# Kernel optimization log

Measured on AMD Instinct MI355X. Metric: run time of the kernel, lower is better.

## Reference

```python
"""One inference step of a hybrid diffusion / flow-matching backbone (interleaved short-conv / chunked-gMLP / MLA trunk, context as an un-noised prefix).

Inputs:
  x_prompt  (BATCH, SEQ, D_MODEL)          context tokens of new requests (group i)
  x_sample  (DEC_BATCH, DEC_SEQ, D_MODEL)  noisy latent tokens, flattened GRID_W-wide grid (group ii)
  cache_ckv (DEC_BATCH, N_MLA_LAYERS, PAST_LEN, KV_RANK)  cached normalised compressed context KV latents
  cache_kpe (DEC_BATCH, N_MLA_LAYERS, PAST_LEN, QK_ROPE)  cached decoupled context keys (un-rotated: context has no position)
  c         (DEC_BATCH, D_MODEL)  conditioning vectors of the latent requests
  c_ctx     (D_MODEL,)            learned constant conditioning vector of context tokens
  followed by the weights.
Output tuple (y_prompt, y_sample, new_ckv, new_kpe):
  y_prompt (BATCH, SEQ, D_MODEL)
  y_sample (DEC_BATCH, DEC_SEQ, D_MODEL)
  new_ckv  (BATCH, N_MLA_LAYERS, SEQ, KV_RANK)
  new_kpe  (BATCH, N_MLA_LAYERS, SEQ, QK_ROPE)
Layer i uses token mixer i % 3 (0: short gated conv, 1: chunked gMLP, 2: multi-head latent attention), followed by a squared-ReLU MLP.
"""
import jax, jax.numpy as jnp
from jax import lax

D_MODEL = 2048
BATCH = 32
SEQ = 256
DEPTH = 4
DEC_BATCH = 4
DEC_SEQ = 2048
PAST_LEN = 512

GRID_W = 64
N_MIXERS = 3
N_CONV_LAYERS = (DEPTH + 2) // 3
N_GMLP_LAYERS = (DEPTH + 1) // 3
N_MLA_LAYERS = DEPTH // 3
CONV_WIDTH = 3
CHUNK = 128
GMLP_WIDTH = D_MODEL
GMLP_GROUPS = 16
GMLP_GROUP_DIM = GMLP_WIDTH // GMLP_GROUPS
N_HEADS = 16
QK_NOPE = 128
QK_ROPE = 64
V_DIM = 128
Q_RANK = 512
KV_RANK = 512
ROPE_THETA = 10000.0
D_FF = 4 * D_MODEL
N_MOD = 6
EPS = 1e-6
Q_BLOCK = 128


def rms_norm(x, g):
    x32 = x.astype(jnp.float32)
    y = x32 * lax.rsqrt(jnp.mean(x32 * x32, axis=-1, keepdims=True) + EPS)
    return (y * g.astype(jnp.float32)).astype(x.dtype)


def modulate(h, shift, scale):
    return h * (1 + scale) + shift


def short_conv_mixer(h, w_in, w_conv, w_out):
    L = h.shape[1]
    bg, cg, hv = jnp.split(h @ w_in, 3, axis=-1)
    pad = CONV_WIDTH // 2
    zp = jnp.pad(cg * hv, ((0, 0), (pad, CONV_WIDTH - 1 - pad), (0, 0)))
    conv = sum(zp[:, k:k + L] * w_conv[k] for k in range(CONV_WIDTH))
    return (bg * conv) @ w_out


def chunk_gmlp_mixer(h, w_in, g_v, w_s, b_s, w_out):
    Bn, L, _ = h.shape
    u, v = jnp.split(h @ w_in, 2, axis=-1)
    v = rms_norm(v, g_v).reshape(Bn, L // CHUNK, CHUNK, GMLP_GROUPS, GMLP_GROUP_DIM)
    v = jnp.einsum('gpq,bnqgd->bnpgd', w_s, v) + b_s.T[:, :, None]
    return (u * v.reshape(Bn, L, GMLP_WIDTH)) @ w_out


def rope_tables(L):
    n_rows = L // GRID_W
    rows = jnp.broadcast_to(jnp.arange(n_rows)[:, None], (n_rows, GRID_W)).reshape(-1)
    cols = jnp.broadcast_to(jnp.arange(GRID_W)[None, :], (n_rows, GRID_W)).reshape(-1)
    nf = QK_ROPE // 4
    inv = 1.0 / (ROPE_THETA ** (jnp.arange(nf, dtype=jnp.float32) / nf))
    ang_r = rows.astype(jnp.float32)[:, None] * inv
    ang_c = cols.astype(jnp.float32)[:, None] * inv
    return (jnp.cos(ang_r), jnp.sin(ang_r), jnp.cos(ang_c), jnp.sin(ang_c))


def rotate(x, cos, sin):
    x1, x2 = jnp.split(x, 2, axis=-1)
    return jnp.concatenate([x1 * cos - x2 * sin, x1 * sin + x2 * cos], axis=-1)


def apply_rope_2d(x, tables):
    cr, sr, cc, sc = [t.reshape((t.shape[0],) + (1,) * (x.ndim - 3) + (t.shape[1],)).astype(x.dtype) for t in tables]
    xr, xc = jnp.split(x, 2, axis=-1)
    return jnp.concatenate([rotate(xr, cr, sr), rotate(xc, cc, sc)], axis=-1)


def mla_project(h, w_q_a, g_q, w_q_b, w_kv_a, g_kv):
    Bn, L, _ = h.shape
    q = (rms_norm(h @ w_q_a, g_q) @ w_q_b).reshape(Bn, L, N_HEADS, QK_NOPE + QK_ROPE)
    kv = h @ w_kv_a
    ckv = rms_norm(kv[..., :KV_RANK], g_kv)
    kpe = kv[..., KV_RANK:]
    return q[..., :QK_NOPE], q[..., QK_NOPE:], ckv, kpe


def mla_attend(q_nope, q_pe, ckv, kpe, w_kv_b, w_o):
    Bn, Lq = q_nope.shape[:2]
    Lk = ckv.shape[1]
    kv = (ckv @ w_kv_b).reshape(Bn, Lk, N_HEADS, QK_NOPE + V_DIM)
    k_nope, v = kv[..., :QK_NOPE], kv[..., QK_NOPE:]
    nb = Lq // Q_BLOCK
    scale = (QK_NOPE + QK_ROPE) ** -0.5

    def to_blocks(t):
        return jnp.moveaxis(t.reshape((Bn, nb, Q_BLOCK) + t.shape[2:]), 1, 0)

    def block(args):
        qn, qp = args
        s = jnp.einsum('bqhd,bkhd->bhqk', qn, k_nope) + jnp.einsum('bqhr,bkr->bhqk', qp, kpe)
        p = jax.nn.softmax(s.astype(jnp.float32) * scale, axis=-1).astype(v.dtype)
        return jnp.einsum('bhqk,bkhd->bqhd', p, v)

    o = lax.map(block, (to_blocks(q_nope), to_blocks(q_pe)))
    o = jnp.moveaxis(o, 0, 1).reshape(Bn, Lq, N_HEADS * V_DIM)
    return o @ w_o


def sq_relu_mlp(h, w1, w2):
    return jnp.square(jax.nn.relu(h @ w1)) @ w2


def setup_inputs(seed: int = 0) -> dict:
    key = jax.random.key(seed)
    ks = iter(jax.random.split(key, 32))

    def nrm(shape, scale=1.0):
        return jax.random.normal(next(ks), shape, jnp.float32) * scale

    D = D_MODEL
    return {
        'x_prompt': nrm((BATCH, SEQ, D)),
        'x_sample': nrm((DEC_BATCH, DEC_SEQ, D)),
        'cache_ckv': nrm((DEC_BATCH, N_MLA_LAYERS, PAST_LEN, KV_RANK)),
        'cache_kpe': nrm((DEC_BATCH, N_MLA_LAYERS, PAST_LEN, QK_ROPE)),
        'c': nrm((DEC_BATCH, D)),
        'c_ctx': nrm((D,)),
        'ada_w': nrm((DEPTH, D, N_MOD * D), 0.5 * D ** -0.5),
        'ada_b': nrm((DEPTH, N_MOD * D), 0.02),
        'norm1': 1.0 + nrm((DEPTH, D), 0.02),
        'norm2': 1.0 + nrm((DEPTH, D), 0.02),
        'conv_w_in': nrm((N_CONV_LAYERS, D, 3 * D), D ** -0.5),
        'conv_w': nrm((N_CONV_LAYERS, CONV_WIDTH, D), 0.5),
        'conv_w_out': nrm((N_CONV_LAYERS, D, D), D ** -0.5),
        'gmlp_w_in': nrm((N_GMLP_LAYERS, D, 2 * GMLP_WIDTH), D ** -0.5),
        'gmlp_g_v': 1.0 + nrm((N_GMLP_LAYERS, GMLP_WIDTH), 0.02),
        'gmlp_w_s': nrm((N_GMLP_LAYERS, GMLP_GROUPS, CHUNK, CHUNK), CHUNK ** -0.5),
        'gmlp_b_s': 1.0 + nrm((N_GMLP_LAYERS, GMLP_GROUPS, CHUNK), 0.1),
        'gmlp_w_out': nrm((N_GMLP_LAYERS, GMLP_WIDTH, D), GMLP_WIDTH ** -0.5),
        'mla_w_q_a': nrm((N_MLA_LAYERS, D, Q_RANK), D ** -0.5),
        'mla_g_q': 1.0 + nrm((N_MLA_LAYERS, Q_RANK), 0.02),
        'mla_w_q_b': nrm((N_MLA_LAYERS, Q_RANK, N_HEADS * (QK_NOPE + QK_ROPE)), Q_RANK ** -0.5),
        'mla_w_kv_a': nrm((N_MLA_LAYERS, D, KV_RANK + QK_ROPE), D ** -0.5),
        'mla_g_kv': 1.0 + nrm((N_MLA_LAYERS, KV_RANK), 0.02),
        'mla_w_kv_b': nrm((N_MLA_LAYERS, KV_RANK, N_HEADS * (QK_NOPE + V_DIM)), KV_RANK ** -0.5),
        'mla_w_o': nrm((N_MLA_LAYERS, N_HEADS * V_DIM, D), (N_HEADS * V_DIM) ** -0.5),
        'mlp_w1': nrm((DEPTH, D, D_FF), D ** -0.5),
        'mlp_w2': nrm((DEPTH, D_FF, D), 0.7 * D_FF ** -0.5),
        'final_norm': 1.0 + nrm((D,), 0.02),
    }


def reference(x_prompt, x_sample, cache_ckv, cache_kpe, c, c_ctx, ada_w, ada_b, norm1, norm2,
              conv_w_in, conv_w, conv_w_out, gmlp_w_in, gmlp_g_v, gmlp_w_s, gmlp_b_s, gmlp_w_out,
              mla_w_q_a, mla_g_q, mla_w_q_b, mla_w_kv_a, mla_g_kv, mla_w_kv_b, mla_w_o,
              mlp_w1, mlp_w2, final_norm):
    rope = rope_tables(x_sample.shape[1])
    xp, xs = x_prompt, x_sample
    new_ckv, new_kpe = [], []
    for i in range(DEPTH):
        mod_p = (jax.nn.silu(c_ctx) @ ada_w[i] + ada_b[i])[None, None, :]
        mod_s = (jax.nn.silu(c) @ ada_w[i] + ada_b[i])[:, None, :]
        sh1p, sc1p, g1p, sh2p, sc2p, g2p = jnp.split(mod_p, N_MOD, axis=-1)
        sh1s, sc1s, g1s, sh2s, sc2s, g2s = jnp.split(mod_s, N_MOD, axis=-1)
        hp = modulate(rms_norm(xp, norm1[i]), sh1p, sc1p)
        hs = modulate(rms_norm(xs, norm1[i]), sh1s, sc1s)
        kind, j = i % N_MIXERS, i // N_MIXERS
        if kind == 0:
            yp = short_conv_mixer(hp, conv_w_in[j], conv_w[j], conv_w_out[j])
            ys = short_conv_mixer(hs, conv_w_in[j], conv_w[j], conv_w_out[j])
        elif kind == 1:
            yp = chunk_gmlp_mixer(hp, gmlp_w_in[j], gmlp_g_v[j], gmlp_w_s[j], gmlp_b_s[j], gmlp_w_out[j])
            ys = chunk_gmlp_mixer(hs, gmlp_w_in[j], gmlp_g_v[j], gmlp_w_s[j], gmlp_b_s[j], gmlp_w_out[j])
        else:
            qn_p, qp_p, ckv_p, kpe_p = mla_project(hp, mla_w_q_a[j], mla_g_q[j], mla_w_q_b[j], mla_w_kv_a[j], mla_g_kv[j])
            yp = mla_attend(qn_p, qp_p, ckv_p, kpe_p, mla_w_kv_b[j], mla_w_o[j])
            new_ckv.append(ckv_p)
            new_kpe.append(kpe_p)
            qn_s, qp_s, ckv_s, kpe_s = mla_project(hs, mla_w_q_a[j], mla_g_q[j], mla_w_q_b[j], mla_w_kv_a[j], mla_g_kv[j])
            qp_s = apply_rope_2d(qp_s, rope)
            kpe_s = apply_rope_2d(kpe_s, rope)
            ckv_all = jnp.concatenate([cache_ckv[:, j], ckv_s], axis=1)
            kpe_all = jnp.concatenate([cache_kpe[:, j], kpe_s], axis=1)
            ys = mla_attend(qn_s, qp_s, ckv_all, kpe_all, mla_w_kv_b[j], mla_w_o[j])
        xp = xp + g1p * yp
        xs = xs + g1s * ys
        hp = modulate(rms_norm(xp, norm2[i]), sh2p, sc2p)
        hs = modulate(rms_norm(xs, norm2[i]), sh2s, sc2s)
        xp = xp + g2p * sq_relu_mlp(hp, mlp_w1[i], mlp_w2[i])
        xs = xs + g2s * sq_relu_mlp(hs, mlp_w1[i], mlp_w2[i])
    y_prompt = rms_norm(xp, final_norm)
    y_sample = rms_norm(xs, final_norm)
    return (y_prompt, y_sample, jnp.stack(new_ckv, axis=1), jnp.stack(new_kpe, axis=1))
```

## Files before the change

### kernel.hip

```cpp
#include <hip/hip_runtime.h>
#include <cstdio>
#include <cstdint>
namespace pg8 {
#define PG8_LAS __attribute__((address_space(3)))
typedef unsigned short bf16_t;
typedef short bf16x8 __attribute__((ext_vector_type(8)));
typedef float f32x4 __attribute__((ext_vector_type(4)));
typedef unsigned u32x4 __attribute__((ext_vector_type(4)));
constexpr int BM = 256, BK = 64, HALF = 128, HTB = HALF * BK * 2  , STAGE_BYTES = 8 * HTB, NXCD = 8, WGM = 8;

__host__ __device__ __forceinline__ int lds_byte(int r, int c) { const int st = (r >> 4) * 2 + (c >> 5), rr = r & 15, cc = c & 31, ob = rr * 64 + cc * 2; return st * 1024 + (ob ^ (((ob >> 9) & 1) << 5)); }
__host__ __device__ __forceinline__ void stage_rc(int b, int& R, int& C) { const int st = b / 1024, sb = b % 1024, swz = sb ^ (((sb >> 9) & 1) << 5); R = (st >> 1) * 16 + swz / 64; C = (st & 1) * 32 + (swz % 64) / 2; }
__host__ __device__ __forceinline__ int perm32(int rho) { const int n = rho >> 4, i = rho & 15; return 8 * (i >> 2) + 4 * n + (i & 3); }

struct Unit { int pm, pn; };
struct Gemm { const bf16_t* A; const bf16_t* Bt; int M, N, K; };

struct StaticOrder {
    int nM, nN, nwg, G, c;
    __host__ __device__ void init(int M, int N, int G_, int c_) { nM = M / BM; nN = N / BM; nwg = nM * nN; G = G_; c = c_; }
    __host__ __device__ bool next(int i, Unit& u) const {
        const long L = (long)i * G + c; if (L >= nwg) return false;
        int wgid = (int)L; { const int q = nwg / NXCD, r = nwg % NXCD, xcd = wgid % NXCD, off = wgid / NXCD; wgid = (xcd < r ? xcd * (q + 1) : r * (q + 1) + (xcd - r) * q) + off; }
        const int nig = WGM * nN, gid = wgid / nig, fm = gid * WGM, gsz = (nM - fm) < WGM ? (nM - fm) : WGM;
        u.pm = fm + ((wgid % nig) % gsz); u.pn = (wgid % nig) / gsz; return true;
    }
    __device__ __forceinline__ void a_ready(const Unit&) const {}
    __device__ __forceinline__ void done(const Unit&) const {}
};
__device__ __forceinline__ unsigned cvt_pk_bf16(float lo, float hi) { unsigned r; asm volatile("v_cvt_pk_bf16_f32 %0, %1, %2" : "=v"(r) : "v"(lo), "v"(hi)); return r; }
__device__ __forceinline__ int cond_of_tile(int pm) { return pm < 32 ? 0 : 1 + ((pm - 32) >> 3); }

struct EpiBf16 {
    static constexpr bool PERM = true, AFTER_DRAIN = false;
    bf16_t* O; int ldc; int act;
    __device__ __forceinline__ void operator()(const f32x4 (&acc)[2][2][4][2], const Unit& u, int wr, int wc, int fr, int fq) const {
        const int row0 = u.pm * BM + wr * 64 + fr, col0 = u.pn * BM + wc * 32 + 8 * fq;
        const f32x4 z4 = (f32x4){0.f, 0.f, 0.f, 0.f};
#pragma unroll
        for (int ai = 0; ai < 2; ++ai)
#pragma unroll
            for (int m = 0; m < 4; ++m) { bf16_t* rowp = O + (size_t)(row0 + ai * HALF + m * 16) * ldc + col0;
#pragma unroll
                for (int bj = 0; bj < 2; ++bj) { f32x4 v0 = acc[ai][bj][m][0], v1 = acc[ai][bj][m][1];
                    if (act) { v0 = __builtin_elementwise_max(v0, z4); v1 = __builtin_elementwise_max(v1, z4); v0 = v0 * v0; v1 = v1 * v1; }
                    u32x4 w; w.x = cvt_pk_bf16(v0[0], v0[1]); w.y = cvt_pk_bf16(v0[2], v0[3]); w.z = cvt_pk_bf16(v1[0], v1[1]); w.w = cvt_pk_bf16(v1[2], v1[3]);
                    *(u32x4*)(rowp + bj * HALF) = w; } }
    }
};
struct EpiRes {
    static constexpr bool PERM = false, AFTER_DRAIN = false;
    float* X; const float* gate; int ldx; int gstride;
    __device__ __forceinline__ void operator()(const f32x4 (&acc)[2][2][4][2], const Unit& u, int wr, int wc, int fr, int fq) const {
        const float* g = gate + (size_t)cond_of_tile(u.pm) * gstride;
        const int row0 = u.pm * BM + wr * 64 + fr, col0 = u.pn * BM + wc * 32 + 4 * fq;
        f32x4 gv[2][2];
#pragma unroll
        for (int bj = 0; bj < 2; ++bj)
#pragma unroll
            for (int n = 0; n < 2; ++n) gv[bj][n] = *(const f32x4*)(g + col0 + bj * HALF + n * 16);
#pragma unroll
        for (int ai = 0; ai < 2; ++ai)
#pragma unroll
            for (int m = 0; m < 4; ++m) { float* rowp = X + (size_t)(row0 + ai * HALF + m * 16) * ldx + col0;
#pragma unroll
                for (int bj = 0; bj < 2; ++bj)
#pragma unroll
                    for (int n = 0; n < 2; ++n) { f32x4* p = (f32x4*)(rowp + bj * HALF + n * 16); const f32x4 old = *p; *p = old + gv[bj][n] * acc[ai][bj][m][n]; }
                asm volatile("" ::: "memory"); }
    }
};

template <class Epi, class Sched, bool ALIGN_EPI = false, bool SP2 = false>
__device__ __forceinline__ void gemm_phase(PG8_LAS unsigned char* lds, const Gemm g, const Sched& S, const Epi& E) {
    int tid_l = threadIdx.x; asm volatile("" : "+v"(tid_l));
    const int tid = tid_l, wid = __builtin_amdgcn_readfirstlane(tid >> 6), lane = tid & 63, wr = wid >> 2, wc = wid & 3, fr = lane & 15, fq = lane >> 4;
    const int K = g.K, nt = K / BK;
    unsigned voffA[2], voffB[2];
#pragma unroll
    for (int i = 0; i < 2; ++i) { int R, C; stage_rc(tid * 16 + i * 8192, R, C); const int Rb = Epi::PERM ? ((R & ~31) + perm32(R & 31)) : R;
        voffA[i] = (unsigned)(R * K + C) * 2u; voffB[i] = (unsigned)(Rb * K + C) * 2u; }
    const size_t kstep = (size_t)(BK * 2);
    const size_t hstep = (size_t)HALF * K * 2;
    const size_t tstep = 2 * hstep;
    const unsigned ldsw = (unsigned)wid * 1024u;
    const int aoff = lds_byte(wr * 64 + fr, fq * 8), boff = lds_byte(wc * 32 + fr, fq * 8);
#define PG8_SA(b, h) (((b) * 2 + (h)) * HTB)
#define PG8_SB(b, h) ((4 + (b) * 2 + (h)) * HTB)
#define PG8_STAGE(bufoff, gbase, voff) do { _Pragma("unroll") for (int _i = 0; _i < 2; ++_i) \
        __builtin_amdgcn_global_load_lds((const unsigned*)((const char*)(gbase) + (voff)[_i]), (PG8_LAS unsigned*)(lds + (bufoff) + ldsw + _i * 8192), 16, 0, 0); } while (0)
#define PG8_LDA(dst, b, h) do { _Pragma("unroll") for (int m = 0; m < 4; ++m) _Pragma("unroll") for (int k = 0; k < 2; ++k) dst[m][k] = *(const PG8_LAS bf16x8*)(lds + PG8_SA(b, h) + aoff + m * 2048 + k * 1024); } while (0)
#define PG8_LDB(dst, b, h) do { _Pragma("unroll") for (int n = 0; n < 2; ++n) _Pragma("unroll") for (int k = 0; k < 2; ++k) dst[n][k] = *(const PG8_LAS bf16x8*)(lds + PG8_SB(b, h) + boff + n * 2048 + k * 1024); } while (0)
// ... 21 lines not shown
        PG8_STAGE(PG8_SB(0, 0), cB, voffB); PG8_STAGE(PG8_SB(0, 1), cB + hstep, voffB); PG8_STAGE(PG8_SA(0, 0), cA, voffA); PG8_STAGE(PG8_SA(0, 1), cA + hstep, voffA);
        if (wr == 1) PG8_BAR;
        PG8_WAIT_V(2); PG8_BAR;
        PG8_STAGE(PG8_SB(1, 0), cB + kstep, voffB); PG8_STAGE(PG8_SA(1, 0), cA + kstep, voffA); PG8_STAGE(PG8_SB(1, 1), cB + hstep + kstep, voffB);
        PG8_WAIT_V(6); PG8_BAR;
    } else {
        PG8_STAGE(PG8_SB(0, 0), cB, voffB); PG8_STAGE(PG8_SA(0, 0), cA, voffA); PG8_STAGE(PG8_SB(0, 1), cB + hstep, voffB); PG8_STAGE(PG8_SA(0, 1), cA + hstep, voffA);
        if (wr == 1) PG8_BAR;
        PG8_WAIT_V(4); PG8_BAR;
        PG8_STAGE(PG8_SB(1, 0), cB + kstep, voffB); PG8_STAGE(PG8_SA(1, 0), cA + kstep, voffA); PG8_STAGE(PG8_SB(1, 1), cB + hstep + kstep, voffB);
        PG8_WAIT_V(6); PG8_BAR;
    }
    for (;;) {
        const bool has_next = S.next(ui + 1, nxt);
        const char* nA = has_next ? (const char*)g.A + (size_t)nxt.pm * tstep : cA; const char* nB = has_next ? (const char*)g.Bt + (size_t)nxt.pn * tstep : cB;
        for (int t = 0; t < nt; t += 2) {
            const bool last = (t == nt - 2);
            const char* a1 = cA + (size_t)(t + 1) * kstep;
            const char* a2 = last ? nA : cA + (size_t)(t + 2) * kstep; const char* b2 = last ? nB : cB + (size_t)(t + 2) * kstep;
            const char* a3 = a2 + kstep; const char* b3 = b2 + kstep;
            if (last && has_next) S.a_ready(nxt);
            if constexpr (SP2) {
            PG8_LDB(B0, 0, 0); PG8_LDB(B1, 0, 1); PG8_SCHED; PG8_LDA(At, 0, 0); PG8_STAGE(PG8_SA(1, 1), a1 + hstep, voffA);
            PG8_WAIT_V(8); PG8_WAIT_L(0); PG8_BAR; PG8_MMA(0, 0, At, B0); PG8_MMA(0, 1, At, B1); PG8_BAR; PG8_SCHED;
            PG8_LDA(At, 0, 1); PG8_STAGE(PG8_SB(0, 0), b2, voffB); PG8_STAGE(PG8_SB(0, 1), b2 + hstep, voffB); PG8_STAGE(PG8_SA(0, 0), a2, voffA);
            PG8_WAIT_V(8); PG8_WAIT_L(0); PG8_BAR; PG8_MMA(1, 0, At, B0); PG8_MMA(1, 1, At, B1); PG8_BAR; PG8_SCHED;
            PG8_LDB(B0, 1, 0); PG8_LDB(B1, 1, 1); PG8_SCHED; PG8_LDA(At, 1, 0); PG8_STAGE(PG8_SA(0, 1), a2 + hstep, voffA);
            PG8_WAIT_V(8); PG8_WAIT_L(0); PG8_BAR; PG8_MMA(0, 0, At, B0); PG8_MMA(0, 1, At, B1); PG8_BAR; PG8_SCHED;
            PG8_LDA(At, 1, 1); PG8_STAGE(PG8_SB(1, 0), b3, voffB); PG8_STAGE(PG8_SB(1, 1), b3 + hstep, voffB); PG8_STAGE(PG8_SA(1, 0), a3, voffA);
            PG8_WAIT_V(8); PG8_WAIT_L(0); PG8_BAR; PG8_MMA(1, 0, At, B0); PG8_MMA(1, 1, At, B1); PG8_BAR; PG8_SCHED;
            } else {
            PG8_LDB(B0, 0, 0); PG8_SCHED; PG8_LDA(At, 0, 0); PG8_STAGE(PG8_SA(1, 1), a1 + hstep, voffA);
            PG8_WAIT_L(8); PG8_BAR; PG8_WAIT_L(0); PG8_MMA(0, 0, At, B0); PG8_BAR; PG8_SCHED;
            PG8_LDB(B1, 0, 1); PG8_STAGE(PG8_SB(0, 0), b2, voffB);
// ... 214 lines not shown
constexpr size_t WS_MODP = 2 * MiB;
constexpr size_t WS_WS = 17 * MiB;
constexpr size_t WS_MLA_A = 18 * MiB;
constexpr size_t WS_QB = 23 * MiB, WS_KVB = 26 * MiB, WS_WO = 30 * MiB;
constexpr size_t WS_GIN = 38 * MiB, WS_GOUT = 54 * MiB;
constexpr size_t WS_COUT = 62 * MiB, WS_CIN = 78 * MiB;
constexpr size_t WS_W1 = 126 * MiB, WS_W2 = 254 * MiB;
constexpr size_t WS_X = 382 * MiB;
constexpr size_t WS_H = 510 * MiB;
constexpr size_t WS_A2 = 574 * MiB;
constexpr size_t WS_BIG = 638 * MiB;
constexpr size_t WS_ABF = WS_BIG, WS_Q = WS_BIG + 40 * MiB, WS_QAN = WS_BIG + 136 * MiB, WS_CKV = WS_BIG + 152 * MiB, WS_KPE = WS_BIG + 170 * MiB;
constexpr size_t WS_KV = 894 * MiB;
constexpr size_t WS_END = 1038 * MiB;
static_assert(WS_ROPE + 64 * 16 * 2 * 4 <= WS_MODP && WS_MODP + (size_t)KS_MOD * NLAYER * 5 * MODROW * 4 <= WS_WS && WS_KPE + (size_t)NKVROWS * 64 * 2 <= WS_KV, "d_ws map");
constexpr int CW_BAR = 1024;
constexpr size_t OUT_Y = 0, OUT_CKV = (size_t)NTOK * DM, OUT_KPE = OUT_CKV + (size_t)NPROMPT * 512, OUT_END = OUT_KPE + (size_t)NPROMPT * 64;

constexpr int RING_OFF = 0, RING_BYTES = 131072;
constexpr int MISC_OFF = RING_BYTES;
constexpr int LDS_BYTES = 147456;
static_assert(att::LDS_BYTES <= RING_BYTES, "attention LDS");

#define GAS __attribute__((address_space(1)))
#define LAS __attribute__((address_space(3)))
typedef unsigned short bf16;
typedef unsigned v4u __attribute__((ext_vector_type(4)));
typedef unsigned v2u __attribute__((ext_vector_type(2)));
typedef float f32x4 __attribute__((ext_vector_type(4)));
typedef short bf16x8 __attribute__((ext_vector_type(8)));
#define LDS_WAIT() asm volatile("s_waitcnt lgkmcnt(0)" ::: "memory")
// ... 193 lines not shown
        float v = P.ada_b[L * MODROW + j];
#pragma unroll
        for (int ks = 0; ks < KS_MOD; ++ks) v += modp[((size_t)(ks * NLAYER + L) * 5 + cd) * MODROW + j];
        if (slot == 1) v = P.norm1[L * DM + cidx] * (1.f + v);
        if (slot == 4) v = P.norm2[L * DM + cidx] * (1.f + v);
        modf[i] = v; }
    float* rope = (float*)(P.ws + WS_ROPE);
    for (int i = gtid; i < 64 * 16; i += NT) { const int pos = i >> 4, j = i & 15;
        double inv = 1.0; for (int q = 0; q < j; ++q) inv *= 0.56234132519034908039;
        const float ang = (float)pos * (float)inv; double sn, cs; sincos_d((double)ang, sn, cs);
        rope[2 * i] = (float)cs; rope[2 * i + 1] = (float)sn; }
}

__device__ __forceinline__ void norm_phase(int L, int which, bool first) {
    const Ctx C = make_ctx(); const Ptrs P = make_ptrs(); const int gw = C.gw, NGW = C.NGW, lane = C.lane;
    const float* modf = (const float*)(P.ws + WS_MODF); float* X = (float*)(P.ws + WS_X); bf16* H = (bf16*)(P.ws + WS_H);
    for (int r0 = gw * 8; r0 < NTOK; r0 += NGW * 8) {
        const int cd = cond_of_row(r0);
        const f32x4* wp = (const f32x4*)(modf + ((size_t)(L * 5 + cd) * 6 + (which ? 4 : 1)) * DM) + lane;
        const f32x4* sp = (const f32x4*)(modf + ((size_t)(L * 5 + cd) * 6 + (which ? 3 : 0)) * DM) + lane;
        f32x4 wv[8], sv[8];
#pragma unroll
        for (int j = 0; j < 8; ++j) { wv[j] = wp[64 * j]; sv[j] = sp[64 * j]; }
        for (int rr = 0; rr < 8; ++rr) { const int row = r0 + rr;
            const float* src = first ? (row < NPROMPT ? P.xp + (size_t)row * DM : P.xs + (size_t)(row - NPROMPT) * DM) : X + (size_t)row * DM;
            const f32x4* xr = (const f32x4*)src + lane;
            f32x4 v[8]; float ss = 0.f;
#pragma unroll
            for (int j = 0; j < 8; ++j) { v[j] = xr[64 * j]; ss += (v[j][0] * v[j][0] + v[j][1] * v[j][1]) + (v[j][2] * v[j][2] + v[j][3] * v[j][3]); }
            const float rstd = 1.0f / sqrtf(wave_sum(ss) * (1.f / DM) + EPS);
            if (first) { f32x4* xo = (f32x4*)(X + (size_t)row * DM) + lane;
#pragma unroll
                for (int j = 0; j < 8; ++j) xo[64 * j] = v[j]; }
            v2u* ho = (v2u*)(H + (size_t)row * DM) + lane;
#pragma unroll
            for (int j = 0; j < 8; ++j) { const f32x4 h = v[j] * rstd * wv[j] + sv[j]; v2u o; o.x = pk2(h[0], h[1]); o.y = pk2(h[2], h[3]); ho[64 * j] = o; }
        }
    }
}
__device__ __forceinline__ void final_norm_phase() {
    const Ctx C = make_ctx(); const Ptrs P = make_ptrs(); const int gw = C.gw, NGW = C.NGW, lane = C.lane;
    const float* X = (const float*)(P.ws + WS_X);
    f32x4 wv[8];
#pragma unroll
    for (int j = 0; j < 8; ++j) wv[j] = ((const f32x4*)P.final_norm)[lane + 64 * j];
    for (int row = gw; row < NTOK; row += NGW) {
        const f32x4* xr = (const f32x4*)(X + (size_t)row * DM) + lane;
        f32x4 v[8]; float ss = 0.f;
#pragma unroll
        for (int j = 0; j < 8; ++j) { v[j] = xr[64 * j]; ss += (v[j][0] * v[j][0] + v[j][1] * v[j][1]) + (v[j][2] * v[j][2] + v[j][3] * v[j][3]); }
        const float rstd = 1.0f / sqrtf(wave_sum(ss) * (1.f / DM) + EPS);
        f32x4* yo = (f32x4*)(P.out + OUT_Y + (size_t)row * DM) + lane;
#pragma unroll
        for (int j = 0; j < 8; ++j) yo[64 * j] = v[j] * rstd * wv[j];
    }
}

__device__ __forceinline__ void conv_elem_phase(int jl) {
    const Ctx C = make_ctx(); const Ptrs P = make_ptrs(); const int gw = C.gw, NGW = C.NGW, lane = C.lane;
    const bf16* U = (const bf16*)(P.ws + WS_BIG); bf16* A2 = (bf16*)(P.ws + WS_A2); const float* cw = P.conv_w + (size_t)jl * 3 * DM;
    for (int item = gw; item < (NTOK / 16) * 4; item += NGW) {
        const int s = item >> 2, cb = item & 3, r0 = s * 16, c = cb * 512 + lane * 8;
        const int seqlen = r0 < NPROMPT ? 256 : SEQ_S, t0 = r0 & (seqlen - 1);
        float w0[8], w1[8], w2[8], zp[8], zc[8], zn[8];
#pragma unroll
        for (int e = 0; e < 8; ++e) { w0[e] = cw[c + e]; w1[e] = cw[DM + c + e]; w2[e] = cw[2 * DM + c + e]; }
#define CONV_Z(dst, row) do { const bf16* up = U + (size_t)(row) * 6144 + c; const bf16x8 cg = *(const bf16x8*)(up + DM), hv = *(const bf16x8*)(up + 2 * DM); \
        _Pragma("unroll") for (int e = 0; e < 8; ++e) dst[e] = bf2f(cg[e]) * bf2f(hv[e]); } while (0)
        if (t0 == 0) {
// ... 97 lines not shown
}

__device__ __forceinline__ void attn_phase(LAS unsigned char* lds) {
    const Ctx C = make_ctx(); const Ptrs P = make_ptrs(); const int G = C.G, c = C.bx;
    const bf16* Q = (const bf16*)(P.ws + WS_Q); const bf16* KV = (const bf16*)(P.ws + WS_KV); const bf16* KPE = (const bf16*)(P.ws + WS_KPE); bf16* O = (bf16*)(P.ws + WS_A2); const float* rope = (const float*)(P.ws + WS_ROPE);
    for (int id = c; id < 1024; id += G) {
        int h, qrow0, kvrow0, nkeys, rp, t0;
        if (id < 512) { const int x = id & 7, y = id >> 3, qb = y & 7, bh = x + 8 * (y >> 3), b = bh >> 4; h = bh & 15;
            qrow0 = NPROMPT + b * SEQ_S + qb * 256; kvrow0 = NPROMPT + b * LKS; nkeys = LKS; rp = 1; t0 = qb * 256; }
        else { const int i2 = id - 512, b = i2 >> 4; h = i2 & 15; qrow0 = b * 256; kvrow0 = b * 256; nkeys = 256; rp = 0; t0 = 0; }
        att::attn_unit(lds, Q + (size_t)qrow0 * att::LDQ + h * 192, KV + (size_t)kvrow0 * att::LDKV + h * 256, KPE + (size_t)kvrow0 * 64,
                       O + (size_t)qrow0 * att::LDO + h * 128, nkeys, rp, t0, rope);
    }
}

#ifndef EN_P0
#define EN_P0 1
#endif
#ifndef EN_NORM
#define EN_NORM 1
#endif
#ifndef EN_G1
#define EN_G1 1
#endif
#ifndef EN_THIN
#define EN_THIN 1
#endif
#ifndef EN_QKV
#define EN_QKV 1
#endif
// ... 10 lines not shown
#define EN_W2 1
#endif
constexpr int N_PHASE_IDS = 2 + 9 * NLAYER + 1;
__global__ void __launch_bounds__(NWAVES * 64, 2) mk_fwd(Args args) {
    extern __shared__ __attribute__((aligned(16))) unsigned char lds_raw[];
    LAS unsigned char* lds = (LAS unsigned char*)lds_raw;
    const int tid = threadIdx.x;
    unsigned char* ws0 = args.ws;
    if (tid < 4) ((LAS unsigned*)(lds + MISC_OFF))[tid] = 0u;
    __syncthreads();
    XcdBarrier bar = xcd_barrier_post((unsigned*)(ws0 + WS_CTL) + CW_BAR, (volatile LAS unsigned*)(lds + MISC_OFF));
    const int lo = args.ph_lo, hi = args.ph_hi; const bool fused = (hi - lo) > 1;
#define PH(id) (lo <= (id) && (id) < hi)
#define SEAM() do { if (fused) xcd_barrier(bar); } while (0)

    if (EN_P0 && PH(0)) { p0a_phase(lds); SEAM(); }
    if (EN_P0 && PH(1)) { p0b_phase(); SEAM(); }

    for (int L = 0; L < NLAYER; ++L) {
        const int kind = L % 3, jl = L / 3, pb = 2 + 9 * L;
        if (EN_NORM && PH(pb + 0)) { norm_phase(L, 0, L == 0); SEAM(); }
        if (EN_G1 && PH(pb + 1)) {
            const Ctx C = make_ctx(); const Ptrs P = make_ptrs(); unsigned char* ws = P.ws; const int G = C.G, bx = C.bx; const float* modf = (const float*)(ws + WS_MODF); (void)modf;
            const bf16* Bt = kind == 0 ? (const bf16*)(ws + WS_CIN) + (size_t)jl * 6144 * DM : kind == 1 ? (const bf16*)(ws + WS_GIN) : (const bf16*)(ws + WS_MLA_A);
            const int N = kind == 0 ? 6144 : kind == 1 ? 4096 : 1280;
            pg8::Gemm g{(const bf16*)(ws + WS_H), Bt, NTOK, N, DM}; pg8::StaticOrder S; S.init(NTOK, N, G, bx);
            pg8::EpiBf16 E{(bf16*)(ws + WS_BIG), N, 0};
            pg8::gemm_phase<pg8::EpiBf16, pg8::StaticOrder, true, true>(lds + RING_OFF, g, S, E);
            SEAM(); }
        if (EN_THIN && PH(pb + 2)) {
            if (kind == 0) conv_elem_phase(jl);
            else if (kind == 1) gmlp_spatial_phase(lds + RING_OFF);
            else mla_thin_phase();
            SEAM(); }
        if (kind == 2) {
            if (EN_QKV && PH(pb + 3)) {
                const Ctx C = make_ctx(); const Ptrs P = make_ptrs(); unsigned char* ws = P.ws; const int G = C.G, bx = C.bx; const float* modf = (const float*)(ws + WS_MODF); (void)modf;
                { pg8::Gemm g{(const bf16*)(ws + WS_QAN), (const bf16*)(ws + WS_QB), NTOK, 3072, 512}; pg8::StaticOrder S; S.init(NTOK, 3072, G, bx);
                  pg8::EpiBf16 E{(bf16*)(ws + WS_Q), 3072, 0};
                  pg8::gemm_phase<pg8::EpiBf16, pg8::StaticOrder, true, true>(lds + RING_OFF, g, S, E); }
                { pg8::Gemm g{(const bf16*)(ws + WS_CKV), (const bf16*)(ws + WS_KVB), NKVROWS, 4096, 512}; pg8::StaticOrder S; S.init(NKVROWS, 4096, G, bx);
                  pg8::EpiBf16 E{(bf16*)(ws + WS_KV), 4096, 0};
                  pg8::gemm_phase<pg8::EpiBf16, pg8::StaticOrder, true, true>(lds + RING_OFF, g, S, E); }
                SEAM(); }
            if (EN_ATT && PH(pb + 4)) { attn_phase(lds + RING_OFF); SEAM(); }
        }
        if (EN_G2 && PH(pb + 5)) {
            const Ctx C = make_ctx(); const Ptrs P = make_ptrs(); unsigned char* ws = P.ws; const int G = C.G, bx = C.bx; const float* modf = (const float*)(ws + WS_MODF); (void)modf;
            const bf16* Bt = kind == 0 ? (const bf16*)(ws + WS_COUT) + (size_t)jl * DM * DM : kind == 1 ? (const bf16*)(ws + WS_GOUT) : (const bf16*)(ws + WS_WO);
            pg8::Gemm g{(const bf16*)(ws + WS_A2), Bt, NTOK, DM, DM}; pg8::StaticOrder S; S.init(NTOK, DM, G, bx);
            pg8::EpiRes E{(float*)(ws + WS_X), modf + (size_t)L * 5 * MODROW + 2 * DM, DM, MODROW};
            pg8::gemm_phase<pg8::EpiRes, pg8::StaticOrder, true, true>(lds + RING_OFF, g, S, E);
            SEAM(); }
        if (EN_NORM && PH(pb + 6)) { norm_phase(L, 1, false); SEAM(); }
        if (EN_W1 && PH(pb + 7)) {
            const Ctx C = make_ctx(); const Ptrs P = make_ptrs(); unsigned char* ws = P.ws; const int G = C.G, bx = C.bx; const float* modf = (const float*)(ws + WS_MODF); (void)modf;
            pg8::Gemm g{(const bf16*)(ws + WS_H), (const bf16*)(ws + WS_W1) + (size_t)L * DFF * DM, NTOK, DFF, DM}; pg8::StaticOrder S; S.init(NTOK, DFF, G, bx);
            pg8::EpiBf16 E{(bf16*)(ws + WS_BIG), DFF, 1};
            pg8::gemm_phase<pg8::EpiBf16, pg8::StaticOrder, true, true>(lds + RING_OFF, g, S, E);
            SEAM(); }
        if (EN_W2 && PH(pb + 8)) {
            const Ctx C = make_ctx(); const Ptrs P = make_ptrs(); unsigned char* ws = P.ws; const int G = C.G, bx = C.bx; const float* modf = (const float*)(ws + WS_MODF); (void)modf;
            pg8::Gemm g{(const bf16*)(ws + WS_BIG), (const bf16*)(ws + WS_W2) + (size_t)L * DM * DFF, NTOK, DM, DFF}; pg8::StaticOrder S; S.init(NTOK, DM, G, bx);
            pg8::EpiRes E{(float*)(ws + WS_X), modf + (size_t)L * 5 * MODROW + 5 * DM, DM, MODROW};
            pg8::gemm_phase<pg8::EpiRes, pg8::StaticOrder, true, true>(lds + RING_OFF, g, S, E);
            SEAM(); }
    }
    if (EN_NORM && PH(N_PHASE_IDS - 1)) final_norm_phase();
#undef PH
#undef SEAM
}

extern "C" void kernel_launch(void* const* d_in, const int* in_sizes, int n_in, void* d_out, int out_size, void* d_ws, size_t ws_size, hipStream_t stream) {
    static int grid = 0;
    if (grid == 0) {
        if (n_in != 28 || in_sizes[0] != NPROMPT * DM || (size_t)out_size != OUT_END || ws_size < WS_END) {
            fprintf(stderr, "kernel_launch: built for 28 inputs, out of %zu floats, >= %zu bytes of workspace; got n_in %d, in0 %d, out %d, ws %zu; nothing launched\n", (size_t)OUT_END, (size_t)WS_END, n_in, n_in > 0 ? in_sizes[0] : -1, out_size, ws_size); grid = -1; return; }
        int dev = 0, cus = 0, per_cu = 0;
        if (hipGetDevice(&dev) != hipSuccess || hipDeviceGetAttribute(&cus, hipDeviceAttributeMultiprocessorCount, dev) != hipSuccess) { fprintf(stderr, "kernel_launch: device query failed\n"); grid = -1; return; }
        if (hipFuncSetAttribute((const void*)mk_fwd, hipFuncAttributeMaxDynamicSharedMemorySize, LDS_BYTES) != hipSuccess) { fprintf(stderr, "kernel_launch: hipFuncSetAttribute failed\n"); grid = -1; return; }
        if (hipOccupancyMaxActiveBlocksPerMultiprocessor(&per_cu, (const void*)mk_fwd, NWAVES * 64, LDS_BYTES) != hipSuccess || per_cu < 1)
// ... 23 lines not shown
```

Measured before the change: 6.739 ms.

## Store residual stream in bf16 and add phase/K repetition probe knobs

Changes the residual stream X in workspace from fp32 to bf16. The residual-add GEMM epilogue now reads packed bf16, adds the gated product and writes bf16, and the norm phases read bf16 rows with 8-element vector loads. This halves the residual read/write traffic in the norm phases and in the G2/W2 epilogues, at the cost of rounding the residual to bf16 after every layer, which reduces precision. It also adds compile-time REP_*/KREP_* knobs that repeat phases or K loops for timing experiments (all default to 1), and raises the CW_BAR constant.

After: 6.428 ms. -4.6%, faster.

```diff
diff --git a/kernel.hip b/kernel.hip
--- a/kernel.hip
+++ b/kernel.hip
@@ -14,7 +14,7 @@
 __host__ __device__ __forceinline__ int perm32(int rho) { const int n = rho >> 4, i = rho & 15; return 8 * (i >> 2) + 4 * n + (i & 3); }
 
 struct Unit { int pm, pn; };
-struct Gemm { const bf16_t* A; const bf16_t* Bt; int M, N, K; };
+struct Gemm { const bf16_t* A; const bf16_t* Bt; int M, N, K, krep; };
 
 struct StaticOrder {
     int nM, nN, nwg, G, c;
@@ -33,7 +33,7 @@
 
 struct EpiBf16 {
     static constexpr bool PERM = true, AFTER_DRAIN = false;
-    bf16_t* O; int ldc; int act;
+    bf16_t* O; int ldc; int act; float scale;
     __device__ __forceinline__ void operator()(const f32x4 (&acc)[2][2][4][2], const Unit& u, int wr, int wc, int fr, int fq) const {
         const int row0 = u.pm * BM + wr * 64 + fr, col0 = u.pn * BM + wc * 32 + 8 * fq;
         const f32x4 z4 = (f32x4){0.f, 0.f, 0.f, 0.f};
@@ -42,32 +42,42 @@
 #pragma unroll
             for (int m = 0; m < 4; ++m) { bf16_t* rowp = O + (size_t)(row0 + ai * HALF + m * 16) * ldc + col0;
 #pragma unroll
-                for (int bj = 0; bj < 2; ++bj) { f32x4 v0 = acc[ai][bj][m][0], v1 = acc[ai][bj][m][1];
+                for (int bj = 0; bj < 2; ++bj) { f32x4 v0 = acc[ai][bj][m][0] * scale, v1 = acc[ai][bj][m][1] * scale;
                     if (act) { v0 = __builtin_elementwise_max(v0, z4); v1 = __builtin_elementwise_max(v1, z4); v0 = v0 * v0; v1 = v1 * v1; }
                     u32x4 w; w.x = cvt_pk_bf16(v0[0], v0[1]); w.y = cvt_pk_bf16(v0[2], v0[3]); w.z = cvt_pk_bf16(v1[0], v1[1]); w.w = cvt_pk_bf16(v1[2], v1[3]);
                     *(u32x4*)(rowp + bj * HALF) = w; } }
     }
 };
 struct EpiRes {
-    static constexpr bool PERM = false, AFTER_DRAIN = false;
-    float* X; const float* gate; int ldx; int gstride;
+    static constexpr bool PERM = true, AFTER_DRAIN = false;
+    bf16_t* X; const float* gate; int ldx; int gstride; float scale;
     __device__ __forceinline__ void operator()(const f32x4 (&acc)[2][2][4][2], const Unit& u, int wr, int wc, int fr, int fq) const {
         const float* g = gate + (size_t)cond_of_tile(u.pm) * gstride;
-        const int row0 = u.pm * BM + wr * 64 + fr, col0 = u.pn * BM + wc * 32 + 4 * fq;
+        const int row0 = u.pm * BM + wr * 64 + fr, col0 = u.pn * BM + wc * 32 + 8 * fq;
+        u32x4 old[2][4][2];
+#pragma unroll
+        for (int ai = 0; ai < 2; ++ai)
+#pragma unroll
+            for (int m = 0; m < 4; ++m)
+#pragma unroll
+                for (int bj = 0; bj < 2; ++bj) old[ai][m][bj] = *(const u32x4*)(X + (size_t)(row0 + ai * HALF + m * 16) * ldx + col0 + bj * HALF);
         f32x4 gv[2][2];
 #pragma unroll
         for (int bj = 0; bj < 2; ++bj)
 #pragma unroll
-            for (int n = 0; n < 2; ++n) gv[bj][n] = *(const f32x4*)(g + col0 + bj * HALF + n * 16);
+            for (int n = 0; n < 2; ++n) gv[bj][n] = *(const f32x4*)(g + col0 + bj * HALF + 4 * n) * scale;
 #pragma unroll
         for (int ai = 0; ai < 2; ++ai)
 #pragma unroll
-            for (int m = 0; m < 4; ++m) { float* rowp = X + (size_t)(row0 + ai * HALF + m * 16) * ldx + col0;
-#pragma unroll
-                for (int bj = 0; bj < 2; ++bj)
-#pragma unroll
-                    for (int n = 0; n < 2; ++n) { f32x4* p = (f32x4*)(rowp + bj * HALF + n * 16); const f32x4 old = *p; *p = old + gv[bj][n] * acc[ai][bj][m][n]; }
-                asm volatile("" ::: "memory"); }
+            for (int m = 0; m < 4; ++m) { bf16_t* rowp = X + (size_t)(row0 + ai * HALF + m * 16) * ldx + col0;
+#pragma unroll
+                for (int bj = 0; bj < 2; ++bj) { const u32x4 o = old[ai][m][bj]; const f32x4 a0 = acc[ai][bj][m][0], a1 = acc[ai][bj][m][1]; const f32x4 g0 = gv[bj][0], g1 = gv[bj][1];
+                    u32x4 w;
+                    w.x = cvt_pk_bf16(__uint_as_float(o.x << 16) + g0[0] * a0[0], __uint_as_float(o.x & 0xffff0000u) + g0[1] * a0[1]);
+                    w.y = cvt_pk_bf16(__uint_as_float(o.y << 16) + g0[2] * a0[2], __uint_as_float(o.y & 0xffff0000u) + g0[3] * a0[3]);
+                    w.z = cvt_pk_bf16(__uint_as_float(o.z << 16) + g1[0] * a1[0], __uint_as_float(o.z & 0xffff0000u) + g1[1] * a1[1]);
+                    w.w = cvt_pk_bf16(__uint_as_float(o.w << 16) + g1[2] * a1[2], __uint_as_float(o.w & 0xffff0000u) + g1[3] * a1[3]);
+                    *(u32x4*)(rowp + bj * HALF) = w; } }
     }
 };
 
@@ -75,7 +85,7 @@
 __device__ __forceinline__ void gemm_phase(PG8_LAS unsigned char* lds, const Gemm g, const Sched& S, const Epi& E) {
     int tid_l = threadIdx.x; asm volatile("" : "+v"(tid_l));
     const int tid = tid_l, wid = __builtin_amdgcn_readfirstlane(tid >> 6), lane = tid & 63, wr = wid >> 2, wc = wid & 3, fr = lane & 15, fq = lane >> 4;
-    const int K = g.K, nt = K / BK;
+    const int K = g.K, nt = K / BK, ntt = nt * g.krep;
     unsigned voffA[2], voffB[2];
 #pragma unroll
     for (int i = 0; i < 2; ++i) { int R, C; stage_rc(tid * 16 + i * 8192, R, C); const int Rb = Epi::PERM ? ((R & ~31) + perm32(R & 31)) : R;
@@ -127,10 +137,10 @@
     for (;;) {
         const bool has_next = S.next(ui + 1, nxt);
         const char* nA = has_next ? (const char*)g.A + (size_t)nxt.pm * tstep : cA; const char* nB = has_next ? (const char*)g.Bt + (size_t)nxt.pn * tstep : cB;
-        for (int t = 0; t < nt; t += 2) {
-            const bool last = (t == nt - 2);
-            const char* a1 = cA + (size_t)(t + 1) * kstep;
-            const char* a2 = last ? nA : cA + (size_t)(t + 2) * kstep; const char* b2 = last ? nB : cB + (size_t)(t + 2) * kstep;
+        for (int t = 0, tm = 0; t < ntt; t += 2, tm = (tm + 2 == nt ? 0 : tm + 2)) {
+            const bool last = (t == ntt - 2); const int tm2 = (tm + 2 == nt) ? 0 : tm + 2;
+            const char* a1 = cA + (size_t)(tm + 1) * kstep;
+            const char* a2 = last ? nA : cA + (size_t)tm2 * kstep; const char* b2 = last ? nB : cB + (size_t)tm2 * kstep;
             const char* a3 = a2 + kstep; const char* b3 = b2 + kstep;
             if (last && has_next) S.a_ready(nxt);
             if constexpr (SP2) {
@@ -375,7 +385,7 @@
 constexpr size_t WS_KV = 894 * MiB;
 constexpr size_t WS_END = 1038 * MiB;
 static_assert(WS_ROPE + 64 * 16 * 2 * 4 <= WS_MODP && WS_MODP + (size_t)KS_MOD * NLAYER * 5 * MODROW * 4 <= WS_WS && WS_KPE + (size_t)NKVROWS * 64 * 2 <= WS_KV, "d_ws map");
-constexpr int CW_BAR = 1024;
+constexpr int CW_BAR = 4096;
 constexpr size_t OUT_Y = 0, OUT_CKV = (size_t)NTOK * DM, OUT_KPE = OUT_CKV + (size_t)NPROMPT * 512, OUT_END = OUT_KPE + (size_t)NPROMPT * 64;
 
 constexpr int RING_OFF = 0, RING_BYTES = 131072;
@@ -599,45 +609,65 @@
 
 __device__ __forceinline__ void norm_phase(int L, int which, bool first) {
     const Ctx C = make_ctx(); const Ptrs P = make_ptrs(); const int gw = C.gw, NGW = C.NGW, lane = C.lane;
-    const float* modf = (const float*)(P.ws + WS_MODF); float* X = (float*)(P.ws + WS_X); bf16* H = (bf16*)(P.ws + WS_H);
+    const float* modf = (const float*)(P.ws + WS_MODF); bf16* X = (bf16*)(P.ws + WS_X); bf16* H = (bf16*)(P.ws + WS_H);
     for (int r0 = gw * 8; r0 < NTOK; r0 += NGW * 8) {
         const int cd = cond_of_row(r0);
-        const f32x4* wp = (const f32x4*)(modf + ((size_t)(L * 5 + cd) * 6 + (which ? 4 : 1)) * DM) + lane;
-        const f32x4* sp = (const f32x4*)(modf + ((size_t)(L * 5 + cd) * 6 + (which ? 3 : 0)) * DM) + lane;
-        f32x4 wv[8], sv[8];
-#pragma unroll
-        for (int j = 0; j < 8; ++j) { wv[j] = wp[64 * j]; sv[j] = sp[64 * j]; }
+        const float* wp = modf + ((size_t)(L * 5 + cd) * 6 + (which ? 4 : 1)) * DM + lane * 8;
+        const float* sp = modf + ((size_t)(L * 5 + cd) * 6 + (which ? 3 : 0)) * DM + lane * 8;
+        f32x4 wv[4][2], sv[4][2];
+#pragma unroll
+        for (int j = 0; j < 4; ++j) { wv[j][0] = *(const f32x4*)(wp + 512 * j); wv[j][1] = *(const f32x4*)(wp + 512 * j + 4); sv[j][0] = *(const f32x4*)(sp + 512 * j); sv[j][1] = *(const f32x4*)(sp + 512 * j + 4); }
         for (int rr = 0; rr < 8; ++rr) { const int row = r0 + rr;
-            const float* src = first ? (row < NPROMPT ? P.xp + (size_t)row * DM : P.xs + (size_t)(row - NPROMPT) * DM) : X + (size_t)row * DM;
-            const f32x4* xr = (const f32x4*)src + lane;
-            f32x4 v[8]; float ss = 0.f;
-#pragma unroll
-            for (int j = 0; j < 8; ++j) { v[j] = xr[64 * j]; ss += (v[j][0] * v[j][0] + v[j][1] * v[j][1]) + (v[j][2] * v[j][2] + v[j][3] * v[j][3]); }
+            f32x4 v[4][2]; float ss = 0.f;
+            if (first) { const float* src = (row < NPROMPT ? P.xp + (size_t)row * DM : P.xs + (size_t)(row - NPROMPT) * DM) + lane * 8;
+#pragma unroll
+                for (int j = 0; j < 4; ++j) { v[j][0] = *(const f32x4*)(src + 512 * j); v[j][1] = *(const f32x4*)(src + 512 * j + 4); }
+#pragma unroll
+                for (int j = 0; j < 4; ++j) { v4u o; o.x = pk2(v[j][0][0], v[j][0][1]); o.y = pk2(v[j][0][2], v[j][0][3]); o.z = pk2(v[j][1][0], v[j][1][1]); o.w = pk2(v[j][1][2], v[j][1][3]);
+                    *(v4u*)(X + (size_t)row * DM + lane * 8 + 512 * j) = o;
+                    v[j][0] = (f32x4){__uint_as_float(o.x << 16), __uint_as_float(o.x & 0xffff0000u), __uint_as_float(o.y << 16), __uint_as_float(o.y & 0xffff0000u)};
+                    v[j][1] = (f32x4){__uint_as_float(o.z << 16), __uint_as_float(o.z & 0xffff0000u), __uint_as_float(o.w << 16), __uint_as_float(o.w & 0xffff0000u)}; }
+            } else { const bf16* src = X + (size_t)row * DM + lane * 8;
+                v4u o[4];
+#pragma unroll
+                for (int j = 0; j < 4; ++j) o[j] = *(const v4u*)(src + 512 * j);
+#pragma unroll
+                for (int j = 0; j < 4; ++j) {
+                    v[j][0] = (f32x4){__uint_as_float(o[j].x << 16), __uint_as_float(o[j].x & 0xffff0000u), __uint_as_float(o[j].y << 16), __uint_as_float(o[j].y & 0xffff0000u)};
+                    v[j][1] = (f32x4){__uint_as_float(o[j].z << 16), __uint_as_float(o[j].z & 0xffff0000u), __uint_as_float(o[j].w << 16), __uint_as_float(o[j].w & 0xffff0000u)}; } }
+#pragma unroll
+            for (int j = 0; j < 4; ++j)
+#pragma unroll
+                for (int h = 0; h < 2; ++h) ss += (v[j][h][0] * v[j][h][0] + v[j][h][1] * v[j][h][1]) + (v[j][h][2] * v[j][h][2] + v[j][h][3] * v[j][h][3]);
             const float rstd = 1.0f / sqrtf(wave_sum(ss) * (1.f / DM) + EPS);
-            if (first) { f32x4* xo = (f32x4*)(X + (size_t)row * DM) + lane;
-#pragma unroll
-                for (int j = 0; j < 8; ++j) xo[64 * j] = v[j]; }
-            v2u* ho = (v2u*)(H + (size_t)row * DM) + lane;
-#pragma unroll
-            for (int j = 0; j < 8; ++j) { const f32x4 h = v[j] * rstd * wv[j] + sv[j]; v2u o; o.x = pk2(h[0], h[1]); o.y = pk2(h[2], h[3]); ho[64 * j] = o; }
+#pragma unroll
+            for (int j = 0; j < 4; ++j) { const f32x4 h0 = v[j][0] * rstd * wv[j][0] + sv[j][0], h1 = v[j][1] * rstd * wv[j][1] + sv[j][1];
+                v4u o; o.x = pk2(h0[0], h0[1]); o.y = pk2(h0[2], h0[3]); o.z = pk2(h1[0], h1[1]); o.w = pk2(h1[2], h1[3]);
+                *(v4u*)(H + (size_t)row * DM + lane * 8 + 512 * j) = o; }
         }
     }
 }
 __device__ __forceinline__ void final_norm_phase() {
     const Ctx C = make_ctx(); const Ptrs P = make_ptrs(); const int gw = C.gw, NGW = C.NGW, lane = C.lane;
-    const float* X = (const float*)(P.ws + WS_X);
-    f32x4 wv[8];
-#pragma unroll
-    for (int j = 0; j < 8; ++j) wv[j] = ((const f32x4*)P.final_norm)[lane + 64 * j];
+    const bf16* X = (const bf16*)(P.ws + WS_X);
+    f32x4 wv[4][2];
+#pragma unroll
+    for (int j = 0; j < 4; ++j) { wv[j][0] = *(const f32x4*)(P.final_norm + lane * 8 + 512 * j); wv[j][1] = *(const f32x4*)(P.final_norm + lane * 8 + 512 * j + 4); }
     for (int row = gw; row < NTOK; row += NGW) {
-        const f32x4* xr = (const f32x4*)(X + (size_t)row * DM) + lane;
-        f32x4 v[8]; float ss = 0.f;
-#pragma unroll
-        for (int j = 0; j < 8; ++j) { v[j] = xr[64 * j]; ss += (v[j][0] * v[j][0] + v[j][1] * v[j][1]) + (v[j][2] * v[j][2] + v[j][3] * v[j][3]); }
+        const bf16* src = X + (size_t)row * DM + lane * 8;
+        v4u o[4]; f32x4 v[4][2]; float ss = 0.f;
+#pragma unroll
+        for (int j = 0; j < 4; ++j) o[j] = *(const v4u*)(src + 512 * j);
+#pragma unroll
+        for (int j = 0; j < 4; ++j) {
+            v[j][0] = (f32x4){__uint_as_float(o[j].x << 16), __uint_as_float(o[j].x & 0xffff0000u), __uint_as_float(o[j].y << 16), __uint_as_float(o[j].y & 0xffff0000u)};
+            v[j][1] = (f32x4){__uint_as_float(o[j].z << 16), __uint_as_float(o[j].z & 0xffff0000u), __uint_as_float(o[j].w << 16), __uint_as_float(o[j].w & 0xffff0000u)};
+#pragma unroll
+            for (int h = 0; h < 2; ++h) ss += (v[j][h][0] * v[j][h][0] + v[j][h][1] * v[j][h][1]) + (v[j][h][2] * v[j][h][2] + v[j][h][3] * v[j][h][3]); }
         const float rstd = 1.0f / sqrtf(wave_sum(ss) * (1.f / DM) + EPS);
-        f32x4* yo = (f32x4*)(P.out + OUT_Y + (size_t)row * DM) + lane;
-#pragma unroll
-        for (int j = 0; j < 8; ++j) yo[64 * j] = v[j] * rstd * wv[j];
+        float* yo = P.out + OUT_Y + (size_t)row * DM + lane * 8;
+#pragma unroll
+        for (int j = 0; j < 4; ++j) { *(f32x4*)(yo + 512 * j) = v[j][0] * rstd * wv[j][0]; *(f32x4*)(yo + 512 * j + 4) = v[j][1] * rstd * wv[j][1]; }
     }
 }
 
@@ -765,6 +795,45 @@
     }
 }
 
+#ifndef KREP_G1
+#define KREP_G1 1
+#endif
+#ifndef KREP_G2
+#define KREP_G2 1
+#endif
+#ifndef KREP_W1
+#define KREP_W1 1
+#endif
+#ifndef KREP_W2
+#define KREP_W2 1
+#endif
+#ifndef REP_P0
+#define REP_P0 1
+#endif
+#ifndef REP_NORM
+#define REP_NORM 1
+#endif
+#ifndef REP_G1
+#define REP_G1 1
+#endif
+#ifndef REP_THIN
+#define REP_THIN 1
+#endif
+#ifndef REP_QKV
+#define REP_QKV 1
+#endif
+#ifndef REP_ATT
+#define REP_ATT 1
+#endif
+#ifndef REP_G2
+#define REP_G2 1
+#endif
+#ifndef REP_W1
+#define REP_W1 1
+#endif
+#ifndef REP_W2
+#define REP_W2 1
+#endif
 #ifndef EN_P0
 #define EN_P0 1
 #endif
@@ -805,57 +874,68 @@
 #define PH(id) (lo <= (id) && (id) < hi)
 #define SEAM() do { if (fused) xcd_barrier(bar); } while (0)
 
-    if (EN_P0 && PH(0)) { p0a_phase(lds); SEAM(); }
-    if (EN_P0 && PH(1)) { p0b_phase(); SEAM(); }
+    if (EN_P0 && PH(0)) {
+_Pragma("unroll 1") for (int rep = 0; rep < REP_P0; ++rep) { p0a_phase(lds); SEAM(); } }
+    if (EN_P0 && PH(1)) {
+_Pragma("unroll 1") for (int rep = 0; rep < REP_P0; ++rep) { p0b_phase(); SEAM(); } }
 
     for (int L = 0; L < NLAYER; ++L) {
         const int kind = L % 3, jl = L / 3, pb = 2 + 9 * L;
-        if (EN_NORM && PH(pb + 0)) { norm_phase(L, 0, L == 0); SEAM(); }
+        if (EN_NORM && PH(pb + 0)) {
+_Pragma("unroll 1") for (int rep = 0; rep < REP_NORM; ++rep) { norm_phase(L, 0, L == 0); SEAM(); } }
         if (EN_G1 && PH(pb + 1)) {
+_Pragma("unroll 1") for (int rep = 0; rep < REP_G1; ++rep) {
             const Ctx C = make_ctx(); const Ptrs P = make_ptrs(); unsigned char* ws = P.ws; const int G = C.G, bx = C.bx; const float* modf = (const float*)(ws + WS_MODF); (void)modf;
             const bf16* Bt = kind == 0 ? (const bf16*)(ws + WS_CIN) + (size_t)jl * 6144 * DM : kind == 1 ? (const bf16*)(ws + WS_GIN) : (const bf16*)(ws + WS_MLA_A);
             const int N = kind == 0 ? 6144 : kind == 1 ? 4096 : 1280;
-            pg8::Gemm g{(const bf16*)(ws + WS_H), Bt, NTOK, N, DM}; pg8::StaticOrder S; S.init(NTOK, N, G, bx);
-            pg8::EpiBf16 E{(bf16*)(ws + WS_BIG), N, 0};
+            pg8::Gemm g{(const bf16*)(ws + WS_H), Bt, NTOK, N, DM, KREP_G1}; pg8::StaticOrder S; S.init(NTOK, N, G, bx);
+            pg8::EpiBf16 E{(bf16*)(ws + WS_BIG), N, 0, 1.0f / KREP_G1};
             pg8::gemm_phase<pg8::EpiBf16, pg8::StaticOrder, true, true>(lds + RING_OFF, g, S, E);
-            SEAM(); }
+            SEAM(); } }
         if (EN_THIN && PH(pb + 2)) {
+_Pragma("unroll 1") for (int rep = 0; rep < REP_THIN; ++rep) {
             if (kind == 0) conv_elem_phase(jl);
             else if (kind == 1) gmlp_spatial_phase(lds + RING_OFF);
             else mla_thin_phase();
-            SEAM(); }
+            SEAM(); } }
         if (kind == 2) {
             if (EN_QKV && PH(pb + 3)) {
+_Pragma("unroll 1") for (int rep = 0; rep < REP_QKV; ++rep) {
                 const Ctx C = make_ctx(); const Ptrs P = make_ptrs(); unsigned char* ws = P.ws; const int G = C.G, bx = C.bx; const float* modf = (const float*)(ws + WS_MODF); (void)modf;
-                { pg8::Gemm g{(const bf16*)(ws + WS_QAN), (const bf16*)(ws + WS_QB), NTOK, 3072, 512}; pg8::StaticOrder S; S.init(NTOK, 3072, G, bx);
-                  pg8::EpiBf16 E{(bf16*)(ws + WS_Q), 3072, 0};
+                { pg8::Gemm g{(const bf16*)(ws + WS_QAN), (const bf16*)(ws + WS_QB), NTOK, 3072, 512, 1}; pg8::StaticOrder S; S.init(NTOK, 3072, G, bx);
+                  pg8::EpiBf16 E{(bf16*)(ws + WS_Q), 3072, 0, 1.0f};
                   pg8::gemm_phase<pg8::EpiBf16, pg8::StaticOrder, true, true>(lds + RING_OFF, g, S, E); }
-                { pg8::Gemm g{(const bf16*)(ws + WS_CKV), (const bf16*)(ws + WS_KVB), NKVROWS, 4096, 512}; pg8::StaticOrder S; S.init(NKVROWS, 4096, G, bx);
-                  pg8::EpiBf16 E{(bf16*)(ws + WS_KV), 4096, 0};
+                { pg8::Gemm g{(const bf16*)(ws + WS_CKV), (const bf16*)(ws + WS_KVB), NKVROWS, 4096, 512, 1}; pg8::StaticOrder S; S.init(NKVROWS, 4096, G, bx);
+                  pg8::EpiBf16 E{(bf16*)(ws + WS_KV), 4096, 0, 1.0f};
                   pg8::gemm_phase<pg8::EpiBf16, pg8::StaticOrder, true, true>(lds + RING_OFF, g, S, E); }
-                SEAM(); }
-            if (EN_ATT && PH(pb + 4)) { attn_phase(lds + RING_OFF); SEAM(); }
+                SEAM(); } }
+            if (EN_ATT && PH(pb + 4)) {
+_Pragma("unroll 1") for (int rep = 0; rep < REP_ATT; ++rep) { attn_phase(lds + RING_OFF); SEAM(); } }
         }
         if (EN_G2 && PH(pb + 5)) {
+_Pragma("unroll 1") for (int rep = 0; rep < REP_G2; ++rep) {
             const Ctx C = make_ctx(); const Ptrs P = make_ptrs(); unsigned char* ws = P.ws; const int G = C.G, bx = C.bx; const float* modf = (const float*)(ws + WS_MODF); (void)modf;
             const bf16* Bt = kind == 0 ? (const bf16*)(ws + WS_COUT) + (size_t)jl * DM * DM : kind == 1 ? (const bf16*)(ws + WS_GOUT) : (const bf16*)(ws + WS_WO);
-            pg8::Gemm g{(const bf16*)(ws + WS_A2), Bt, NTOK, DM, DM}; pg8::StaticOrder S; S.init(NTOK, DM, G, bx);
-            pg8::EpiRes E{(float*)(ws + WS_X), modf + (size_t)L * 5 * MODROW + 2 * DM, DM, MODROW};
+            pg8::Gemm g{(const bf16*)(ws + WS_A2), Bt, NTOK, DM, DM, KREP_G2}; pg8::StaticOrder S; S.init(NTOK, DM, G, bx);
+            pg8::EpiRes E{(bf16*)(ws + WS_X), rep ? (const float*)(ws + WS_CTL) : modf + (size_t)L * 5 * MODROW + 2 * DM, DM, rep ? 0 : MODROW, 1.0f / KREP_G2};
             pg8::gemm_phase<pg8::EpiRes, pg8::StaticOrder, true, true>(lds + RING_OFF, g, S, E);
-            SEAM(); }
-        if (EN_NORM && PH(pb + 6)) { norm_phase(L, 1, false); SEAM(); }
+            SEAM(); } }
+        if (EN_NORM && PH(pb + 6)) {
+_Pragma("unroll 1") for (int rep = 0; rep < REP_NORM; ++rep) { norm_phase(L, 1, false); SEAM(); } }
         if (EN_W1 && PH(pb + 7)) {
+_Pragma("unroll 1") for (int rep = 0; rep < REP_W1; ++rep) {
             const Ctx C = make_ctx(); const Ptrs P = make_ptrs(); unsigned char* ws = P.ws; const int G = C.G, bx = C.bx; const float* modf = (const float*)(ws + WS_MODF); (void)modf;
-            pg8::Gemm g{(const bf16*)(ws + WS_H), (const bf16*)(ws + WS_W1) + (size_t)L * DFF * DM, NTOK, DFF, DM}; pg8::StaticOrder S; S.init(NTOK, DFF, G, bx);
-            pg8::EpiBf16 E{(bf16*)(ws + WS_BIG), DFF, 1};
+            pg8::Gemm g{(const bf16*)(ws + WS_H), (const bf16*)(ws + WS_W1) + (size_t)L * DFF * DM, NTOK, DFF, DM, KREP_W1}; pg8::StaticOrder S; S.init(NTOK, DFF, G, bx);
+            pg8::EpiBf16 E{(bf16*)(ws + WS_BIG), DFF, 1, 1.0f / KREP_W1};
             pg8::gemm_phase<pg8::EpiBf16, pg8::StaticOrder, true, true>(lds + RING_OFF, g, S, E);
-            SEAM(); }
+            SEAM(); } }
         if (EN_W2 && PH(pb + 8)) {
+_Pragma("unroll 1") for (int rep = 0; rep < REP_W2; ++rep) {
             const Ctx C = make_ctx(); const Ptrs P = make_ptrs(); unsigned char* ws = P.ws; const int G = C.G, bx = C.bx; const float* modf = (const float*)(ws + WS_MODF); (void)modf;
-            pg8::Gemm g{(const bf16*)(ws + WS_BIG), (const bf16*)(ws + WS_W2) + (size_t)L * DM * DFF, NTOK, DM, DFF}; pg8::StaticOrder S; S.init(NTOK, DM, G, bx);
-            pg8::EpiRes E{(float*)(ws + WS_X), modf + (size_t)L * 5 * MODROW + 5 * DM, DM, MODROW};
+            pg8::Gemm g{(const bf16*)(ws + WS_BIG), (const bf16*)(ws + WS_W2) + (size_t)L * DM * DFF, NTOK, DM, DFF, KREP_W2}; pg8::StaticOrder S; S.init(NTOK, DM, G, bx);
+            pg8::EpiRes E{(bf16*)(ws + WS_X), rep ? (const float*)(ws + WS_CTL) : modf + (size_t)L * 5 * MODROW + 5 * DM, DM, rep ? 0 : MODROW, 1.0f / KREP_W2};
             pg8::gemm_phase<pg8::EpiRes, pg8::StaticOrder, true, true>(lds + RING_OFF, g, S, E);
-            SEAM(); }
+            SEAM(); } }
     }
     if (EN_NORM && PH(N_PHASE_IDS - 1)) final_norm_phase();
 #undef PH
```
